# Optimization experiments

Measured on AMD Instinct MI355X. Metric: run time of the kernel, lower is better.

Reference implementation:

```python
"""Four layers of an interleaved hybrid streaming-encoder trunk (chunk-causal, CHUNK = 64 frames).

Layer i uses token mixer (i mod 3) alone, then the channel mixer:
  0: chunked attention over a 9-chunk key band with a learned clipped relative-position bias (QK-norm)
  1: DSA-style sparse attention: a lightweight indexer picks top-k chunk-causal keys, which are gathered (QK-norm + rotary)
  2: stick-breaking attention (no softmax, no positions), strictly causal, swept in 128-query blocks
Channel mixer: gated MLP with a causal depthwise conv (width 3) between the up-projection and the SiLU gate.
Input  x: (BATCH, SEQ, D_MODEL) float32.  Output: (BATCH, SEQ, D_MODEL).
"""
import jax, jax.numpy as jnp
from jax import lax

D_MODEL = 1024
BATCH = 8
SEQ = 4096
DEPTH = 4

CHUNK = 64
N_MIXERS = 3
N_HEADS = 16
HEAD_DIM = D_MODEL // N_HEADS
LEFT_CHUNKS = 8
BAND = (LEFT_CHUNKS + 1) * CHUNK
MAX_REL = 256
N_REL = 2 * MAX_REL + 1
IDX_HEADS = 8
IDX_DIM = 64
TOPK_MAX = 256
B_QBLOCK = 32
B_SPLITS = (D_MODEL, 2 * D_MODEL, 3 * D_MODEL,
            3 * D_MODEL + IDX_HEADS * IDX_DIM,
            3 * D_MODEL + IDX_HEADS * IDX_DIM + IDX_DIM)
B_PROJ = 3 * D_MODEL + IDX_HEADS * IDX_DIM + IDX_DIM + IDX_HEADS
C_QBLOCK = 128
D_FF = 2816
CONV_W = 3
ROPE_THETA = 10000.0
EPS = 1e-6
N_A = (DEPTH + 2) // 3
N_B = (DEPTH + 1) // 3
N_C = DEPTH // 3


def rmsnorm(x, g):
    xf = x.astype(jnp.float32)
    y = xf * lax.rsqrt(jnp.mean(xf * xf, axis=-1, keepdims=True) + EPS)
    return (y * g.astype(jnp.float32)).astype(x.dtype)


def rope_tables(seq, dim):
    inv = ROPE_THETA ** (-jnp.arange(0, dim, 2, dtype=jnp.float32) / dim)
    ang = jnp.arange(seq, dtype=jnp.float32)[:, None] * inv[None, :]
    return jnp.cos(ang)[:, None, :], jnp.sin(ang)[:, None, :]


def rope(x, cos, sin):
    half = x.shape[-1] // 2
    c = cos.astype(x.dtype)
    s = sin.astype(x.dtype)
    x1, x2 = x[..., :half], x[..., half:]
    return jnp.concatenate([x1 * c - x2 * s, x2 * c + x1 * s], axis=-1)


def mixer_chunk_relbias(h, w_qkv, q_norm, k_norm, rel_bias, w_o):
    bsz, seq, _ = h.shape
    n_chunks = seq // CHUNK
    pad = LEFT_CHUNKS * CHUNK
    q, k, v = jnp.split((h @ w_qkv).reshape(bsz, seq, 3, N_HEADS, HEAD_DIM), 3, axis=2)
    q = rmsnorm(q[:, :, 0], q_norm)
    k = rmsnorm(k[:, :, 0], k_norm)
    v = v[:, :, 0]
    kp = jnp.pad(k, ((0, 0), (pad, 0), (0, 0), (0, 0)))
    vp = jnp.pad(v, ((0, 0), (pad, 0), (0, 0), (0, 0)))
    rel = jnp.clip(jnp.arange(CHUNK)[:, None] - jnp.arange(BAND)[None, :] + pad,
                   -MAX_REL, MAX_REL) + MAX_REL
    bias = rel_bias.astype(jnp.float32)[:, rel]
    scale = HEAD_DIM ** -0.5
    qc = q.reshape(bsz, n_chunks, CHUNK, N_HEADS, HEAD_DIM).swapaxes(0, 1)

    def one_chunk(args):
        c, q_blk = args
        k_band = lax.dynamic_slice_in_dim(kp, c * CHUNK, BAND, axis=1)
        v_band = lax.dynamic_slice_in_dim(vp, c * CHUNK, BAND, axis=1)
        s = jnp.einsum('bqhd,bkhd->bhqk', q_blk, k_band).astype(jnp.float32) * scale + bias
        valid = (c * CHUNK - pad + jnp.arange(BAND)) >= 0
        s = jnp.where(valid[None, None, None, :], s, -jnp.inf)
        p = jax.nn.softmax(s, axis=-1).astype(v_band.dtype)
        return jnp.einsum('bhqk,bkhd->bqhd', p, v_band)

    o = lax.map(one_chunk, (jnp.arange(n_chunks), qc))
    o = o.swapaxes(0, 1).reshape(bsz, seq, D_MODEL)
    return o @ w_o


def mixer_indexed_sparse(h, w_in, q_norm, k_norm, w_o, cos, sin):
    bsz, seq, _ = h.shape
    q, k, v, qi, ki, wi = jnp.split(h @ w_in, B_SPLITS, axis=-1)
    q = rope(rmsnorm(q.reshape(bsz, seq, N_HEADS, HEAD_DIM), q_norm), cos, sin)
    k = rope(rmsnorm(k.reshape(bsz, seq, N_HEADS, HEAD_DIM), k_norm), cos, sin)
    v = v.reshape(bsz, seq, N_HEADS, HEAD_DIM)
    qi = rope(qi.reshape(bsz, seq, IDX_HEADS, IDX_DIM), cos, sin)
    ki = rope(ki.reshape(bsz, seq, 1, IDX_DIM), cos, sin)[:, :, 0]
    wi = wi.astype(jnp.float32) * IDX_HEADS ** -0.5
    topk = min(TOPK_MAX, seq // 4)
    n_blk = seq // B_QBLOCK
    key_pos = jnp.arange(seq)
    scale = HEAD_DIM ** -0.5

    def to_blocks(a):
        return a.reshape(bsz, n_blk, B_QBLOCK, *a.shape[2:]).swapaxes(0, 1)

    def one_block(args):
        blk, q_b, qi_b, wi_b = args
        t = blk * B_QBLOCK + jnp.arange(B_QBLOCK)
        limit = (t // CHUNK + 1) * CHUNK
        logits = jnp.einsum('bqhd,bsd->bqhs', qi_b, ki).astype(jnp.float32) * IDX_DIM ** -0.5
        score = jnp.einsum('bqh,bqhs->bqs', wi_b, jax.nn.relu(logits))
        adm = key_pos[None, :] < limit[:, None]
        score = jnp.where(adm[None], score, -jnp.inf)
        _, idx = lax.top_k(score, topk)
        sel_ok = idx < limit[None, :, None]
        k_sel = jax.vmap(lambda kb, ib: kb[ib])(k, idx)
        v_sel = jax.vmap(lambda vb, ib: vb[ib])(v, idx)
        s = jnp.einsum('bqhd,bqkhd->bhqk', q_b, k_sel).astype(jnp.float32) * scale
        s = jnp.where(sel_ok[:, None], s, -jnp.inf)
        p = jax.nn.softmax(s, axis=-1).astype(v_sel.dtype)
        return jnp.einsum('bhqk,bqkhd->bqhd', p, v_sel)

    o = lax.map(one_block, (jnp.arange(n_blk), to_blocks(q), to_blocks(qi), to_blocks(wi)))
    o = o.swapaxes(0, 1).reshape(bsz, seq, D_MODEL)
    return o @ w_o


def mixer_stick_breaking(h, w_qkv, w_o):
    bsz, seq, _ = h.shape
    q, k, v = jnp.split((h @ w_qkv).reshape(bsz, seq, 3, N_HEADS, HEAD_DIM), 3, axis=2)
    q, k, v = q[:, :, 0], k[:, :, 0], v[:, :, 0]
    n_blk = seq // C_QBLOCK
    key_pos = jnp.arange(seq)
    scale = HEAD_DIM ** -0.5
    qb = q.reshape(bsz, n_blk, C_QBLOCK, N_HEADS, HEAD_DIM).swapaxes(0, 1)

    def one_block(args):
        blk, q_b = args
        t = blk * C_QBLOCK + jnp.arange(C_QBLOCK)
        z = jnp.einsum('bqhd,bshd->bhqs', q_b, k).astype(jnp.float32) * scale
        causal = (key_pos[None, :] < t[:, None])[None, None]
        log_beta = jax.nn.log_sigmoid(z)
        log_keep = jnp.where(causal, jax.nn.log_sigmoid(-z), 0.0)
        rev = lax.cumsum(log_keep, axis=3, reverse=True)
        after = jnp.concatenate([rev[..., 1:], jnp.zeros_like(rev[..., :1])], axis=-1)
        a = jnp.where(causal, jnp.exp(log_beta + after), 0.0)
        return jnp.einsum('bhqs,bshd->bqhd', a.astype(v.dtype), v)

    o = lax.map(one_block, (jnp.arange(n_blk), qb))
    o = o.swapaxes(0, 1).reshape(bsz, seq, D_MODEL)
    return o @ w_o


def conv_ffn(h, w_in, conv_w, conv_b, w_down):
    seq = h.shape[1]
    a = h @ w_in
    ap = jnp.pad(a, ((0, 0), (CONV_W - 1, 0), (0, 0)))
    c = conv_b + sum(ap[:, i:i + seq] * conv_w[i] for i in range(CONV_W))
    g, u = jnp.split(c, 2, axis=-1)
    return (jax.nn.silu(g) * u) @ w_down


def setup_inputs(seed: int = 0) -> dict:
    key = jax.random.key(seed)
    ks = jax.random.split(key, 20)
    f32 = jnp.float32
    D = D_MODEL

    def w(k, shape, fan_in):
        return jax.random.normal(k, shape, f32) * fan_in ** -0.5

    def gain(k, shape):
        return 1.0 + 0.1 * jax.random.normal(k, shape, f32)

    return {
        "x": jax.random.normal(ks[0], (BATCH, SEQ, D), f32),
        "norm1_g": gain(ks[1], (DEPTH, D)),
        "norm2_g": gain(ks[2], (DEPTH, D)),
        "a_w_qkv": w(ks[3], (N_A, D, 3 * D), D),
        "a_q_norm": gain(ks[4], (N_A, HEAD_DIM)),
        "a_k_norm": gain(ks[5], (N_A, HEAD_DIM)),
        "a_rel_bias": 0.1 * jax.random.normal(ks[6], (N_A, N_HEADS, N_REL), f32),
        "a_w_o": w(ks[7], (N_A, D, D), D),
        "b_w_in": w(ks[8], (N_B, D, B_PROJ), D),
        "b_q_norm": gain(ks[9], (N_B, HEAD_DIM)),
        "b_k_norm": gain(ks[10], (N_B, HEAD_DIM)),
        "b_w_o": w(ks[11], (N_B, D, D), D),
        "c_w_qkv": w(ks[12], (N_C, D, 3 * D), D),
        "c_w_o": w(ks[13], (N_C, D, D), D),
        "ffn_w_in": w(ks[14], (DEPTH, D, 2 * D_FF), D),
        "ffn_conv_w": w(ks[15], (DEPTH, CONV_W, 2 * D_FF), CONV_W),
        "ffn_conv_b": 0.01 * jax.random.normal(ks[16], (DEPTH, 2 * D_FF), f32),
        "ffn_w_down": w(ks[17], (DEPTH, D_FF, D), D_FF),
    }


def reference(x, norm1_g, norm2_g, a_w_qkv, a_q_norm, a_k_norm, a_rel_bias, a_w_o,
              b_w_in, b_q_norm, b_k_norm, b_w_o, c_w_qkv, c_w_o,
              ffn_w_in, ffn_conv_w, ffn_conv_b, ffn_w_down):
    seq = x.shape[1]
    cos, sin = rope_tables(seq, HEAD_DIM)
    ia = ib = ic = 0
    for layer in range(DEPTH):
        h = rmsnorm(x, norm1_g[layer])
        kind = layer % N_MIXERS
        if kind == 0:
            y = mixer_chunk_relbias(h, a_w_qkv[ia], a_q_norm[ia], a_k_norm[ia], a_rel_bias[ia], a_w_o[ia])
            ia += 1
        elif kind == 1:
            y = mixer_indexed_sparse(h, b_w_in[ib], b_q_norm[ib], b_k_norm[ib], b_w_o[ib], cos, sin)
            ib += 1
        else:
            y = mixer_stick_breaking(h, c_w_qkv[ic], c_w_o[ic])
            ic += 1
        x = x + y
        h = rmsnorm(x, norm2_g[layer])
        x = x + conv_ffn(h, ffn_w_in[layer], ffn_conv_w[layer], ffn_conv_b[layer], ffn_w_down[layer])
    return x
```

## Files before the change

kernel.hip:

```cpp
#include <hip/hip_runtime.h>
#include <hip/hip_cooperative_groups.h>
#include <cstdio>
#include <cstdint>
namespace cg = cooperative_groups;
namespace pg8 {
#define PG8_LAS __attribute__((address_space(3)))
typedef unsigned short bf16_t;
typedef short bf16x8 __attribute__((ext_vector_type(8)));
typedef float f32x4 __attribute__((ext_vector_type(4)));
typedef unsigned u32x4 __attribute__((ext_vector_type(4)));
constexpr int BM = 256, BK = 64, HALF = 128, HTB = HALF * BK * 2  , STAGE_BYTES = 8 * HTB, NXCD = 8, WGM = 8;

__host__ __device__ __forceinline__ int lds_byte(int r, int c) { const int st = (r >> 4) * 2 + (c >> 5), rr = r & 15, cc = c & 31, ob = rr * 64 + cc * 2; return st * 1024 + (ob ^ (((ob >> 9) & 1) << 5)); }
__host__ __device__ __forceinline__ void stage_rc(int b, int& R, int& C) { const int st = b / 1024, sb = b % 1024, swz = sb ^ (((sb >> 9) & 1) << 5); R = (st >> 1) * 16 + swz / 64; C = (st & 1) * 32 + (swz % 64) / 2; }
__host__ __device__ __forceinline__ int perm32(int rho) { const int n = rho >> 4, i = rho & 15; return 8 * (i >> 2) + 4 * n + (i & 3); }

struct Unit { int pm, pn; };
struct Gemm { const bf16_t* A; const bf16_t* Bt; int M, N, K; };

struct StaticOrder {
    int nM, nN, nwg, G, c;
    __host__ __device__ void init(int M, int N, int G_, int c_) { nM = M / BM; nN = N / BM; nwg = nM * nN; G = G_; c = c_; }
    __host__ __device__ bool next(int i, Unit& u) const {
        const long L = (long)i * G + c; if (L >= nwg) return false;
// ... 337 lines not shown
            PG8_WAIT_V(8); PG8_WAIT_L(0); PG8_BAR; PG8_MMA(1, 0, At, B0); PG8_MMA(1, 1, At, B1); PG8_BAR; PG8_SCHED;
            } else {
            PG8_LDB(B0, 0, 0); PG8_SCHED; PG8_LDA(At, 0, 0); PG8_STAGE(PG8_SA(1, 1), a1 + hstep, voffA);
            PG8_WAIT_L(8); PG8_BAR; PG8_WAIT_L(0); PG8_MMA(0, 0, At, B0); PG8_BAR; PG8_SCHED;
            PG8_LDB(B1, 0, 1); PG8_STAGE(PG8_SB(0, 0), b2, voffB);
            PG8_BAR; PG8_WAIT_L(0); PG8_MMA(0, 1, At, B1); PG8_BAR;
            PG8_LDA(At, 0, 1); PG8_STAGE(PG8_SA(0, 0), a2, voffA);
            PG8_BAR; PG8_WAIT_L(0); PG8_MMA(1, 0, At, B0); PG8_BAR; PG8_SCHED;
            PG8_STAGE(PG8_SB(0, 1), b2 + hstep, voffB);
            PG8_WAIT_V(6); PG8_BAR; PG8_MMA(1, 1, At, B1); PG8_BAR;
            PG8_LDB(B0, 1, 0); PG8_SCHED; PG8_LDA(At, 1, 0); PG8_STAGE(PG8_SA(0, 1), a2 + hstep, voffA);
            PG8_WAIT_L(8); PG8_BAR; PG8_WAIT_L(0); PG8_MMA(0, 0, At, B0); PG8_BAR; PG8_SCHED;
            PG8_LDB(B1, 1, 1); PG8_STAGE(PG8_SB(1, 0), b3, voffB);
            PG8_BAR; PG8_WAIT_L(0); PG8_MMA(0, 1, At, B1); PG8_BAR;
            PG8_LDA(At, 1, 1); PG8_STAGE(PG8_SA(1, 0), a3, voffA);
            PG8_BAR; PG8_WAIT_L(0); PG8_MMA(1, 0, At, B0); PG8_BAR; PG8_SCHED;
            PG8_STAGE(PG8_SB(1, 1), b3 + hstep, voffB);
            PG8_WAIT_V(6); PG8_BAR; PG8_MMA(1, 1, At, B1); PG8_BAR;
            }
        }
        if constexpr (ALIGN_EPI) { if (wr == 0) PG8_BAR; }
        if constexpr (!Epi::AFTER_DRAIN) { E(acc, cur, wr, wc, fr, fq); S.done(cur); }
        if (!has_next) break;
#pragma unroll
        for (int a = 0; a < 2; ++a)
#pragma unroll
            for (int b = 0; b < 2; ++b)
#pragma unroll
                for (int m = 0; m < 4; ++m)
#pragma unroll
                    for (int n = 0; n < 2; ++n) acc[a][b][m][n] = (f32x4){0.f, 0.f, 0.f, 0.f};
        cur = nxt; cA = nA; cB = nB; ++ui;
        if constexpr (ALIGN_EPI) { if (wr == 1) PG8_BAR; }
    }
    PG8_WAIT_V(0);
    if constexpr (!ALIGN_EPI) { if (wr == 0) PG8_BAR; }
    PG8_BAR;
    if constexpr (Epi::AFTER_DRAIN) { E.fused(acc, cur, wr, wc, fr, fq, lds, wid, lane); S.done(cur); }
#undef PG8_SA
#undef PG8_SB
#undef PG8_STAGE
#undef PG8_LDA
#undef PG8_LDB
#undef PG8_MMA
#undef PG8_WAIT_V
#undef PG8_WAIT_L
#undef PG8_BAR
#undef PG8_SCHED
}
}
constexpr int SEQ = 4096, NB = 8, DM = 1024, NH = 16, HD = 64, MTOK = NB * SEQ, DFF = 2816, NFF2 = 2 * DFF, DEPTH = 4;
constexpr int NQK_A = 2048, NQK_B = 2816;
constexpr int MHALF = MTOK / 2;
constexpr int NTHREADS = 512, NWAVES = 8;
constexpr float LOG2E = 1.4426950408889634f;
constexpr size_t MiB = 1u << 20;
constexpr size_t WS_CTL = 0, CTL_BYTES = 64 * 1024;
constexpr size_t WS_ROPE = 1 * MiB;
constexpr size_t WS_SSQ = 128 * 1024;
constexpr size_t WS_W = 2 * MiB, W_LAYER = 26 * MiB, WL_QK = 0, WL_V = 5632 * 1024, WL_O = WL_V + 2 * MiB, WL_IN = WL_O + 2 * MiB, WL_D = WL_IN + 11 * MiB;
constexpr size_t WS_XN = 106 * MiB, WS_OB = 170 * MiB, WS_SCR = WS_XN;
constexpr size_t WS_QO = 234 * MiB, WS_K = 298 * MiB, WS_VT = 362 * MiB, WS_QI = 426 * MiB, WS_KI = 458 * MiB, WS_WI = 462 * MiB, WS_MASK = 463 * MiB;
constexpr size_t WS_HM = 234 * MiB, WS_EF = 410 * MiB, WS_EL = 416 * MiB, WS_END = 498 * MiB;
static_assert(WL_D + (size_t)DM * DFF * 2 <= W_LAYER, "weights per layer");
static_assert(WS_W + DEPTH * W_LAYER <= WS_XN && WS_MASK + 16 * MiB <= WS_END && WS_HM + (size_t)MTOK * DFF * 2 <= WS_EF && WS_EF + (size_t)256 * NFF2 * 4 <= WS_EL && WS_EL + (size_t)256 * NFF2 * 4 <= WS_END, "ws map");

#define LAS __attribute__((address_space(3)))
typedef unsigned short bf16;
typedef short bf16x8 __attribute__((ext_vector_type(8)));
typedef float f32x4 __attribute__((ext_vector_type(4)));
typedef float f32x16 __attribute__((ext_vector_type(16)));
typedef unsigned u32x4 __attribute__((ext_vector_type(4)));
typedef unsigned u32x2 __attribute__((ext_vector_type(2)));
typedef float f32x2_t __attribute__((ext_vector_type(2))); typedef __bf16 bf16x2_t __attribute__((ext_vector_type(2)));
__device__ __forceinline__ unsigned cvtpk(float lo, float hi) { f32x2_t v = {lo, hi}; bf16x2_t b = __builtin_convertvector(v, bf16x2_t); return __builtin_bit_cast(unsigned, b); }
__device__ __forceinline__ float bf2f(unsigned short h) { return __uint_as_float((unsigned)h << 16); }
__device__ __forceinline__ float wave_sum(float v) {
#pragma unroll
    for (int o = 1; o < 64; o <<= 1) v += __shfl_xor(v, o);
    return v;
}
__device__ __forceinline__ unsigned wave_sum_u32(unsigned v) {
    v += (unsigned)__builtin_amdgcn_update_dpp(0, (int)v, 0x111, 0xf, 0xf, true);
    v += (unsigned)__builtin_amdgcn_update_dpp(0, (int)v, 0x112, 0xf, 0xf, true);
    v += (unsigned)__builtin_amdgcn_update_dpp(0, (int)v, 0x114, 0xf, 0xf, true);
    v += (unsigned)__builtin_amdgcn_update_dpp(0, (int)v, 0x118, 0xf, 0xf, true);
    v += (unsigned)__builtin_amdgcn_update_dpp(0, (int)v, 0x142, 0xa, 0xf, true);
    v += (unsigned)__builtin_amdgcn_update_dpp(0, (int)v, 0x143, 0xc, 0xf, true);
    return (unsigned)__builtin_amdgcn_readlane((int)v, 63);
}
__device__ __forceinline__ int lane_id() { unsigned ones = ~0u; asm volatile("" : "+s"(ones)); return (int)__builtin_amdgcn_mbcnt_hi(ones, __builtin_amdgcn_mbcnt_lo(ones, 0u)); }
__device__ __forceinline__ int pi_row(int i) { return (i & ~12) | ((i & 4) << 1) | ((i & 8) >> 1); }

struct Params {
    const float* x; const float* norm1_g; const float* norm2_g;
    const float* a_w_qkv; const float* a_q_norm; const float* a_k_norm; const float* a_rel_bias; const float* a_w_o;
    const float* b_w_in; const float* b_q_norm; const float* b_k_norm; const float* b_w_o;
    const float* c_w_qkv; const float* c_w_o;
    const float* ffn_w_in; const float* ffn_conv_w; const float* ffn_conv_b; const float* ffn_w_down;
    float* out; unsigned char* ws;
};

__device__ __forceinline__ void transpose_item(const float* W, int K, int ldw, int src_col0, int nvalid, bf16* WT, int dst_row0, int perm, const float* gk, LAS float* scr, int item, int lane) {
    const int kblks = K / 64, nb = item / kblks, kb = item % kblks, k0 = 64 * kb, n0 = 32 * nb;
    const int nn = n0 + (lane & 31); const bool ok = nn < nvalid;
    float wv[32];
#pragma unroll
    for (int i = 0; i < 32; ++i) { const int kk = 2 * i + (lane >> 5); wv[i] = ok ? W[(size_t)(k0 + kk) * ldw + src_col0 + nn] : 0.f; }
    if (gk) {
#pragma unroll
        for (int i = 0; i < 32; ++i) wv[i] *= gk[k0 + 2 * i + (lane >> 5)];
    }
#pragma unroll
    for (int i = 0; i < 32; ++i) { const int kk = 2 * i + (lane >> 5); scr[kk * 33 + (lane & 31)] = wv[i]; }
    asm volatile("s_waitcnt lgkmcnt(0)" ::: "memory");
    int L = dst_row0 + n0;
    if (perm == 1) { const int l = L & 255; L = (L & ~255) | (((l >> 5) & 1) * 128 + (l >> 6) * 32); }
    else if (perm == 2) { const int hb = L >= DFF ? 1 : 0, c = L - hb * DFF; L = (c >> 7) * 256 + hb * 128 + (c & 127); }
// ... 108 lines not shown
            softmax_step(p0, p1, m, l, o0, o1);
            pv_tile(o0, o1, Vt + (size_t)h * HD * MTOK, key0, p0, p1, r32, hi);
        }
        l += __shfl_xor(l, 32);
        store_o(O, qrow, h, o0, o1, 1.0f / l, hi);
    }
}
__device__ __forceinline__ void attnC_phase(const bf16* Q, const bf16* K, const bf16* Vt, bf16* O, int vw, int nvw, int tid) {
    const int lane = tid & 63, r32 = lane & 31, hi = lane >> 5;
    for (int u = vw; u < NB * NH * 128; u += nvw) {
        int bh, qb; attn_unit_of(u, bh, qb); const int b = bh >> 4, h = bh & 15;
        const size_t qrow = (size_t)b * SEQ + qb * 32 + r32; const int t = qb * 32 + r32;
        bf16x8 qr[4]; load_q(qr, Q, qrow, h, hi);
        f32x16 o0 = (f32x16){}, o1 = (f32x16){}; float R = 0.f;
        for (int kt = qb >> 1; kt >= 0; --kt) {
            const size_t key0 = (size_t)b * SEQ + (size_t)kt * 64;
            f32x16 p0, p1; qk_tile(p0, p1, K + h * HD, key0, DM, qr, r32, hi);
            const int kb = kt * 64 + 8 * hi;
            float lk[32], lb[32];
#pragma unroll
            for (int e = 0; e < 32; ++e) { const int r = e & 15, half = e >> 4; const float z = half ? p1[r] : p0[r];
                const int key = kb + 32 * half + 16 * (r >> 3) + (r & 7);
                const float sp = fmaxf(z, 0.f) + __builtin_amdgcn_logf(1.f + __builtin_amdgcn_exp2f(-fabsf(z)));
                const bool valid = key < t;
                lk[e] = valid ? -sp : 0.f; lb[e] = valid ? (z - sp) : -INFINITY; }
            float G[4], ex[32];
#pragma unroll
            for (int gi = 0; gi < 4; ++gi) { float run = 0.f;
#pragma unroll
                for (int i = 7; i >= 0; --i) { ex[gi * 8 + i] = run; run += lk[gi * 8 + i]; }
                G[gi] = run; }
            float Gp[4];
#pragma unroll
            for (int gi = 0; gi < 4; ++gi) Gp[gi] = __shfl_xor(G[gi], 32);
            float suf[4]; float run = 0.f;
#pragma unroll
            for (int gi = 3; gi >= 0; --gi) { suf[gi] = run + (hi == 0 ? Gp[gi] : 0.f); run += G[gi] + Gp[gi]; }
#pragma unroll
            for (int e = 0; e < 32; ++e) { const float a = __builtin_amdgcn_exp2f(lb[e] + R + suf[e >> 3] + ex[e]); if (e < 16) p0[e] = a; else p1[e - 16] = a; }
            R += run;
            pv_tile(o0, o1, Vt + (size_t)h * HD * MTOK, key0, p0, p1, r32, hi);
            if (__all(R < -300.f)) break;
        }
        store_o(O, qrow, h, o0, o1, 1.0f, hi);
    }
}
constexpr int TP = 144;
constexpr int TILE_B = 64 * TP, KVBUF_B = 2 * TILE_B;
constexpr int PAIR_B = 2 * KVBUF_B;
struct KVStage { u32x4 k, v; };
__device__ __forceinline__ void kv_issue(KVStage& st, const bf16* Kh, const bf16* Vth, size_t key0, int tid) {
    const int row = tid >> 3, ch = tid & 7;
    st.k = *(const u32x4*)(Kh + (key0 + row) * DM + ch * 8);
    st.v = *(const u32x4*)(Vth + (size_t)row * MTOK + key0 + ch * 8);
}
__device__ __forceinline__ void kv_write(const KVStage& st, LAS unsigned char* buf, int tid) {
    const int row = tid >> 3, ch = tid & 7;
    *(LAS u32x4*)(buf + row * TP + ch * 16) = st.k;
    *(LAS u32x4*)(buf + TILE_B + row * TP + ch * 16) = st.v;
}
template <bool INIT = true> __device__ __forceinline__ void qk_lds(f32x16& p0, f32x16& p1, const LAS unsigned char* buf, const bf16x8 (&qr)[4], int r32, int hi) {
    const LAS unsigned char* kp = buf + pi_row(r32) * TP + hi * 16;
    if (INIT) { p0 = (f32x16){}; p1 = (f32x16){}; }
#pragma unroll
    for (int d0 = 0; d0 < 4; ++d0) {
        const bf16x8 k0 = *(const LAS bf16x8*)(kp + d0 * 32), k1 = *(const LAS bf16x8*)(kp + 32 * TP + d0 * 32);
        p0 = MFMA32(k0, qr[d0], p0); p1 = MFMA32(k1, qr[d0], p1);
    }
}
__device__ __forceinline__ void pv_lds(f32x16& o0, f32x16& o1, const LAS unsigned char* buf, const f32x16& p0, const f32x16& p1, int r32, int hi) {
    const LAS unsigned char* vp = buf + TILE_B + r32 * TP + hi * 16;
#pragma unroll
    for (int half = 0; half < 2; ++half)
#pragma unroll
        for (int s = 0; s < 2; ++s) {
            const f32x16& p = half ? p1 : p0;
            u32x4 w; w.x = cvtpk(p[8 * s + 0], p[8 * s + 1]); w.y = cvtpk(p[8 * s + 2], p[8 * s + 3]); w.z = cvtpk(p[8 * s + 4], p[8 * s + 5]); w.w = cvtpk(p[8 * s + 6], p[8 * s + 7]);
            const bf16x8 pf = __builtin_bit_cast(bf16x8, w);
            const bf16x8 v0 = *(const LAS bf16x8*)(vp + half * 64 + s * 32), v1 = *(const LAS bf16x8*)(vp + 32 * TP + half * 64 + s * 32);
            o0 = MFMA32(v0, pf, o0); o1 = MFMA32(v1, pf, o1);
        }
}
#define WG_BARRIER_L() do { asm volatile("s_waitcnt lgkmcnt(0)" ::: "memory"); __builtin_amdgcn_s_barrier(); asm volatile("" ::: "memory"); } while (0)
#define WG_BARRIER() do { asm volatile("s_waitcnt vmcnt(0) lgkmcnt(0)" ::: "memory"); __builtin_amdgcn_s_barrier(); asm volatile("" ::: "memory"); } while (0)
__device__ __forceinline__ void blk_unit_of(int u, int& bh, int& ub) { bh = u >> 4; ub = u & 15; if ((u >> 8) & 1) ub = 15 - ub; }

template <bool FIXED> __device__ __forceinline__ void attnA_blk(const bf16* Q, const bf16* K, const bf16* Vt, bf16* O, const float* rel_bias, float ref, LAS unsigned char* lds, int vcu, int G, int tid) {
    LAS float* biasL = (LAS float*)(lds + 2 * PAIR_B);
    for (int i = tid; i < 16 * 513; i += NTHREADS) biasL[(i / 513) * 516 + (i % 513)] = rel_bias[i] * LOG2E - (FIXED ? ref : 0.f);
    __syncthreads();
    const int lane = tid & 63, r32 = lane & 31, hi = lane >> 5, wid = __builtin_amdgcn_readfirstlane(tid >> 6);
#pragma unroll 1
    for (int u = vcu; u < NB * NH * 16; u += G) {
        int bh, ub; blk_unit_of(u, bh, ub); const int b = bh >> 4, h = bh & 15, qb = ub * 8 + wid, c = qb >> 1, qh = qb & 1;
        const size_t qrow = (size_t)b * SEQ + qb * 32 + r32;
        bf16x8 qr[4]; load_q(qr, Q, qrow, h, hi);
        f32x16 o0 = (f32x16){}, o1 = (f32x16){}; float m = -1e30f, l = 0.f;
        const LAS float* bl = biasL + h * 516;
        const bf16* Kh = K + h * HD; const bf16* Vth = Vt + (size_t)h * HD * MTOK;
        const int c0 = ub * 4, t_lo = c0 >= 8 ? c0 - 8 : 0, t_hi = c0 + 3;
        const size_t kbase = (size_t)b * SEQ; const int ntl = t_hi - t_lo + 1;
        KVStage sa, sb;
        kv_issue(sa, Kh, Vth, kbase + (size_t)t_lo * 64, tid); kv_issue(sb, Kh, Vth, kbase + (size_t)(t_lo + 1) * 64, tid);
        kv_write(sa, lds, tid); kv_write(sb, lds + KVBUF_B, tid); WG_BARRIER();
#define ATT_PAIR(IT) do { const int it_ = (IT); LAS unsigned char* pb = lds + ((it_ >> 1) & 1) * PAIR_B; \
            if (it_ + 2 < ntl) { kv_issue(sa, Kh, Vth, kbase + (size_t)(t_lo + it_ + 2) * 64, tid); kv_issue(sb, Kh, Vth, kbase + (size_t)(t_lo + it_ + 3) * 64, tid); } \
            { const int t = t_lo + it_; LAS unsigned char* buf = pb; ATT_COMPUTE } \
            { const int t = t_lo + it_ + 1; LAS unsigned char* buf = pb + KVBUF_B; ATT_COMPUTE } \
            if (it_ + 2 < ntl) { LAS unsigned char* nb = lds + (((it_ >> 1) + 1) & 1) * PAIR_B; kv_write(sa, nb, tid); kv_write(sb, nb + KVBUF_B, tid); } \
            WG_BARRIER(); } while (0)
#define ATT_COMPUTE             if (t >= c - 8 && t <= c) { \
                const int kt = t - c + 8; \
                f32x16 p0, p1; \
                if (kt > 4) { \
                    const LAS float* bp = bl + ((8 - kt) * 64 + qh * 32 + r32 - 8 * hi + 256); \
_Pragma("unroll") \
                    for (int r = 0; r < 16; ++r) { p0[r] = bp[-(16 * (r >> 3) + (r & 7))]; p1[r] = bp[-(16 * (r >> 3) + (r & 7)) - 32]; } \
                } else if (kt == 4) { \
                    const int base = 4 * 64 + qh * 32 + r32 - 8 * hi; \
_Pragma("unroll") \
                    for (int r = 0; r < 16; ++r) { const int d0 = base - (16 * (r >> 3) + (r & 7)); const int d1 = d0 - 32; \
                        p0[r] = bl[(d0 < 256 ? d0 : 256) + 256]; p1[r] = bl[(d1 < 256 ? d1 : 256) + 256]; } \
                } else { const float bc = bl[512]; \
_Pragma("unroll") \
                    for (int r = 0; r < 16; ++r) { p0[r] = bc; p1[r] = bc; } } \
                qk_lds<false>(p0, p1, buf, qr, r32, hi); \
                if (FIXED) { float sacc = 0.f; \
_Pragma("unroll") \
                    for (int r = 0; r < 16; ++r) { p0[r] = __builtin_amdgcn_exp2f(p0[r]); p1[r] = __builtin_amdgcn_exp2f(p1[r]); sacc += p0[r] + p1[r]; } \
                    l += sacc; \
                } else softmax_step(p0, p1, m, l, o0, o1); \
                pv_lds(o0, o1, buf, p0, p1, r32, hi); \
            }
#pragma unroll 1
        for (int it = 0; it < ntl; it += 2) ATT_PAIR(it);
#undef ATT_COMPUTE
        l += __shfl_xor(l, 32);
        store_o(O, qrow, h, o0, o1, 1.0f / l, hi);
    }
}
template <bool FIXED> __device__ __forceinline__ void attnB_blk(const bf16* Q, const bf16* K, const bf16* Vt, bf16* O, const unsigned long long* MASK, float ref, LAS unsigned char* lds, int vcu, int G, int tid) {
    const int lane = tid & 63, r32 = lane & 31, hi = lane >> 5, wid = __builtin_amdgcn_readfirstlane(tid >> 6);
#pragma unroll 1
    for (int u = vcu; u < NB * NH * 16; u += G) {
        int bh, ub; blk_unit_of(u, bh, ub); const int b = bh >> 4, h = bh & 15, qb = ub * 8 + wid;
        const size_t qrow = (size_t)b * SEQ + qb * 32 + r32;
        bf16x8 qr[4]; load_q(qr, Q, qrow, h, hi);
        f32x16 o0 = (f32x16){}, o1 = (f32x16){}; float m = -1e30f, l = 0.f;
        const unsigned long long* mrow = MASK + qrow * 64;
        const int ntile = (qb >> 1) + 1, t_hi = ub * 4 + 3;
        const bf16* Kh = K + h * HD; const bf16* Vth = Vt + (size_t)h * HD * MTOK;
        const size_t kbase = (size_t)b * SEQ; const int ntl = t_hi + 1, t_lo = 0;
        KVStage sa, sb;
        kv_issue(sa, Kh, Vth, kbase, tid); kv_issue(sb, Kh, Vth, kbase + 64, tid);
        unsigned long long mw_next = mrow[0];
        kv_write(sa, lds, tid); kv_write(sb, lds + KVBUF_B, tid); WG_BARRIER();
#define ATT_COMPUTE const unsigned long long mw = mw_next; if (t + 1 < ntile) mw_next = mrow[t + 1]; \
            if (t < ntile) { \
 \
                const int n0 = (int)~((unsigned)mw >> (8 * hi)), n1 = (int)~((unsigned)(mw >> 32) >> (8 * hi)); \
                f32x16 p0, p1; \
_Pragma("unroll") \
                for (int r = 0; r < 16; ++r) { const int bit = 16 * (r >> 3) + (r & 7); \
                    const float i0 = __int_as_float(__builtin_amdgcn_sbfe(n0, bit, 1) & (int)0xFF800000), i1 = __int_as_float(__builtin_amdgcn_sbfe(n1, bit, 1) & (int)0xFF800000); \
                    p0[r] = FIXED ? i0 - ref : i0; p1[r] = FIXED ? i1 - ref : i1; } \
                qk_lds<false>(p0, p1, buf, qr, r32, hi); \
                if (FIXED) { float sacc = 0.f; \
_Pragma("unroll") \
                    for (int r = 0; r < 16; ++r) { p0[r] = __builtin_amdgcn_exp2f(p0[r]); p1[r] = __builtin_amdgcn_exp2f(p1[r]); sacc += p0[r] + p1[r]; } \
                    l += sacc; \
                } else softmax_step(p0, p1, m, l, o0, o1); \
                pv_lds(o0, o1, buf, p0, p1, r32, hi); \
            }
#pragma unroll 1
        for (int it = 0; it < ntl; it += 2) ATT_PAIR(it);
#undef ATT_COMPUTE
        l += __shfl_xor(l, 32);
        store_o(O, qrow, h, o0, o1, 1.0f / l, hi);
    }
}
__device__ __forceinline__ void attnC_blk(const bf16* Q, const bf16* K, const bf16* Vt, bf16* O, LAS unsigned char* lds, int vcu, int G, int tid) {
    const int lane = tid & 63, r32 = lane & 31, hi = lane >> 5, wid = __builtin_amdgcn_readfirstlane(tid >> 6);
    LAS unsigned* flags = (LAS unsigned*)(lds + 2 * KVBUF_B);
#pragma unroll 1
    for (int u = vcu; u < NB * NH * 16; u += G) {
        int bh, ub; blk_unit_of(u, bh, ub); const int b = bh >> 4, h = bh & 15, qb = ub * 8 + wid;
        const size_t qrow = (size_t)b * SEQ + qb * 32 + r32; const int tq = qb * 32 + r32;
        bf16x8 qr[4]; load_q(qr, Q, qrow, h, hi);
        f32x16 o0 = (f32x16){}, o1 = (f32x16){}; float R = 0.f; bool done = false;
        const int t_hi = ub * 4 + 3, t_me = qb >> 1;
        const bf16* Kh = K + h * HD; const bf16* Vth = Vt + (size_t)h * HD * MTOK;
        KVStage st; kv_issue(st, Kh, Vth, (size_t)b * SEQ + (size_t)t_hi * 64, tid); kv_write(st, lds, tid); WG_BARRIER();
#pragma unroll 1
        for (int t = t_hi, it = 0; t >= 0; --t, ++it) {
            LAS unsigned char* buf = lds + (it & 1) * KVBUF_B;
            if (t > 0) kv_issue(st, Kh, Vth, (size_t)b * SEQ + (size_t)(t - 1) * 64, tid);
            if (t <= t_me && !done) {
                f32x16 p0, p1; qk_lds(p0, p1, buf, qr, r32, hi);
                const int kb = t * 64 + 8 * hi;
                const bool diag = (t == t_me);
                float lk[32], lb[32];
#pragma unroll
                for (int e = 0; e < 32; ++e) { const int r = e & 15, half = e >> 4; const float z = half ? p1[r] : p0[r];
                    const float sp = __builtin_amdgcn_logf(1.f + __builtin_amdgcn_exp2f(fminf(z, 80.f)));
                    lk[e] = -sp; lb[e] = z - sp; }
                if (diag) {
#pragma unroll
                    for (int e = 0; e < 32; ++e) { const int r = e & 15, half = e >> 4; const int key = kb + 32 * half + 16 * (r >> 3) + (r & 7);
                        const bool valid = key < tq; lk[e] = valid ? lk[e] : 0.f; lb[e] = valid ? lb[e] : -INFINITY; }
                }
                float Gs[4], ex[32];
#pragma unroll
                for (int gi = 0; gi < 4; ++gi) { float run = 0.f;
#pragma unroll
                    for (int i = 7; i >= 0; --i) { ex[gi * 8 + i] = run; run += lk[gi * 8 + i]; }
                    Gs[gi] = run; }
                float Gp[4];
#pragma unroll
                for (int gi = 0; gi < 4; ++gi) Gp[gi] = __shfl_xor(Gs[gi], 32);
                float suf[4]; float run = 0.f;
#pragma unroll
                for (int gi = 3; gi >= 0; --gi) { suf[gi] = R + run + (hi == 0 ? Gp[gi] : 0.f); run += Gs[gi] + Gp[gi]; }
#pragma unroll
                for (int e = 0; e < 32; ++e) { const float a = __builtin_amdgcn_exp2f(lb[e] + (suf[e >> 3] + ex[e])); if (e < 16) p0[e] = a; else p1[e - 16] = a; }
                R += run;
                pv_lds(o0, o1, buf, p0, p1, r32, hi);
                done = __all(R < -300.f);
            }
            if (lane == 0) flags[(it & 1) * 8 + wid] = (done || t == 0) ? 0u : 1u;
            if (t > 0) kv_write(st, lds + ((it + 1) & 1) * KVBUF_B, tid);
            WG_BARRIER();
            unsigned any = 0u;
#pragma unroll
            for (int w = 0; w < 8; ++w) any |= flags[(it & 1) * 8 + w];
            if (any == 0u) break;
        }
        store_o(O, qrow, h, o0, o1, 1.0f, hi);
        WG_BARRIER();
    }
}
#define XB_TMO      128
#define XB_XCNT(j)  (256  + 64 * (j))
#define XB_XSUB(j)  (1280 + 64 * (j))
#define XB_XGEN(j)  (2304 + 64 * (j))
// ... 286 lines not shown
#define WI WSL(float, WS_WI)
#define MASK WSL(unsigned long long, WS_MASK)
#define SSQ WSL(float, WS_SSQ)
#define OB WSL(bf16, WS_OB)
#define DUMMY1 p.out
#define DUMMY2 p.out
#define EF WSL(float, WS_EF)
#define EL WSL(float, WS_EL)
#define HM WSL(bf16, WS_HM)
#define SCR p.out
    LAS float* PART = (LAS float*)(lds + 131072 + 1024);
    {
        LAS float* scr = (LAS float*)(lds + wave * 16384);
        for (int it = gw; it < DEPTH * ITEMS_PER_LAYER; it += ngw) {
            const int l = it / ITEMS_PER_LAYER; int r = it % ITEMS_PER_LAYER; const int kind = l % 3, li = l / 3;
            unsigned char* wl = ws + WS_W + (size_t)l * W_LAYER;
            const float* wqkv = kind == 0 ? p.a_w_qkv + (size_t)li * DM * 3072 : (kind == 1 ? p.b_w_in : p.c_w_qkv);
            const int ldq = kind == 1 ? 3656 : 3072;
            const float* g1 = p.norm1_g + (size_t)l * DM; const float* g2 = p.norm2_g + (size_t)l * DM;
            const float* wo = kind == 0 ? p.a_w_o + (size_t)li * DM * DM : (kind == 1 ? p.b_w_o : p.c_w_o);
            if (r < 1024) { transpose_item(wqkv, DM, ldq, 0, 2048, (bf16*)(wl + WL_QK), 0, 1, g1, scr, r, lane); continue; } r -= 1024;
            if (r < 384) { if (kind == 1) transpose_item(wqkv, DM, ldq, 3072, 584, (bf16*)(wl + WL_QK), 2048, 1, g1, scr, r, lane); continue; } r -= 384;
            if (r < 512) { transpose_item(wqkv, DM, ldq, 2048, 1024, (bf16*)(wl + WL_V), 0, 0, g1, scr, r, lane); continue; } r -= 512;
            if (r < 512) { transpose_item(wo, DM, DM, 0, 1024, (bf16*)(wl + WL_O), 0, 0, nullptr, scr, r, lane); continue; } r -= 512;
            if (r < 2816) { transpose_item(p.ffn_w_in + (size_t)l * DM * NFF2, DM, NFF2, 0, NFF2, (bf16*)(wl + WL_IN), 0, 2, g2, scr, r, lane); continue; } r -= 2816;
            transpose_item(p.ffn_w_down + (size_t)l * DFF * DM, DFF, DM, 0, DM, (bf16*)(wl + WL_D), 0, 0, nullptr, scr, r, lane);
        }
        for (int i = gtid; i < SEQ * 32; i += ngt) {
            const int pos = i >> 5, x = i & 31;
            const float inv = exp2f(-(float)x * (13.287712379549449f / 32.0f));
            const float ang = (float)pos * inv;
            const double rev = (double)ang * 0.15915494309189535; const float fr = (float)(rev - floor(rev));
            ROPE[i] = (f32x2_t){__builtin_amdgcn_cosf(fr), __builtin_amdgcn_sinf(fr)};
        }
        for (int m = gw; m < MTOK; m += ngw) xb_row(p.x + (size_t)m * DM, XN + (size_t)m * DM, SSQ + (size_t)m * 4, lane);
    }
    grid.sync();

    for (int l = 0; l < DEPTH; ++l) {
        const int kind = l % 3, li = l / 3;
        unsigned char* wl = ws + WS_W + (size_t)l * W_LAYER;
        const bf16* WQK = (const bf16*)(wl + WL_QK); const bf16* WV = (const bf16*)(wl + WL_V); const bf16* WO = (const bf16*)(wl + WL_O);
        const bf16* WIN = (const bf16*)(wl + WL_IN); const bf16* WD = (const bf16*)(wl + WL_D);
        for (int rep_ = 0; rep_ < PROBE_REP(0); ++rep_) {
        {
            pg8::Gemm g{XN, WQK, MTOK, kind == 1 ? NQK_B : NQK_A, DM}; pg8::StaticOrder S; S.init(MTOK, g.N, G, bx);
            pg8::EpiQKV E{kind, QO, KB, QI, KI, WI, kind == 1 ? p.b_q_norm : p.a_q_norm + li * HD, kind == 1 ? p.b_k_norm : p.a_k_norm + li * HD, (const pg8::f32x2v*)ROPE, 0.125f * LOG2E, 0.35355339059327373f * 0.125f, SSQ};
#ifndef NO_QKV
            pg8::gemm_phase<pg8::EpiQKV, pg8::StaticOrder, true, true>(lds, g, S, E, wave);
#endif
        }
        {
            pg8::Gemm g{WV, XN, DM, MTOK, DM}; pg8::StaticOrder S; S.init(DM, MTOK, G, bx);
            pg8::EpiVt E{VT, MTOK, SSQ};
            pg8::gemm_phase<pg8::EpiVt, pg8::StaticOrder, true, true>(lds, g, S, E, wave);
        }
        }
        GRID_SYNC();
#ifndef NO_A
        for (int rep_ = 0; rep_ < PROBE_REP(1); ++rep_)
        if (kind == 0) { FRESH_TID(t_); const float* gq_ = p.a_q_norm + li * HD; const float* gk_ = p.a_k_norm + li * HD; const float* rb_ = p.a_rel_bias + (size_t)li * NH * 513;
            float mq = 0.f, mk = 0.f, bmax = -1e30f, bmin = 1e30f;
            for (int i = 0; i < HD; ++i) { mq = fmaxf(mq, fabsf(gq_[i])); mk = fmaxf(mk, fabsf(gk_[i])); }
            for (int i = (t_ & 63); i < NH * 513; i += 64) { const float v = rb_[i] * LOG2E; bmax = fmaxf(bmax, v); bmin = fminf(bmin, v); }
#pragma unroll
            for (int o = 1; o < 64; o <<= 1) { bmax = fmaxf(bmax, __shfl_xor(bmax, o)); bmin = fminf(bmin, __shfl_xor(bmin, o)); }
            const float qk2 = 8.2f * mq * mk * LOG2E, ref = qk2 + bmax;
            if (__builtin_amdgcn_readfirstlane(ref - (bmin - qk2) <= 100.f ? 1 : 0)) attnA_blk<true>(QO, KB, VT, OB, rb_, ref, lds, vcu, G, t_);
            else attnA_blk<false>(QO, KB, VT, OB, rb_, 0.f, lds, vcu, G, t_); }
#endif
        if (kind == 1) {
#ifndef NO_B1
            for (int rep_ = 0; rep_ < PROBE_REP(2); ++rep_)
            { FRESH_TID(t_); b1_phase(QI, KI, WI, SCR + (size_t)bx * 32 * 4096, MASK, lds, vcu, G, t_); }
#endif
            GRID_SYNC();
#ifndef NO_B2
            for (int rep_ = 0; rep_ < PROBE_REP(3); ++rep_)
            { FRESH_TID(t_); float mq = 0.f, mk = 0.f;
              for (int i = 0; i < HD; ++i) { mq = fmaxf(mq, fabsf(p.b_q_norm[i])); mk = fmaxf(mk, fabsf(p.b_k_norm[i])); }
              const float ref = 8.2f * mq * mk * LOG2E;
              if (__builtin_amdgcn_readfirstlane(ref <= 50.f ? 1 : 0)) attnB_blk<true>(QO, KB, VT, OB, MASK, ref, lds, vcu, G, t_);
              else attnB_blk<false>(QO, KB, VT, OB, MASK, 0.f, lds, vcu, G, t_); }
#endif
        }
#ifndef NO_C
        for (int rep_ = 0; rep_ < PROBE_REP(4); ++rep_)
        if (kind == 2) { FRESH_TID(t_); attnC_blk(QO, KB, VT, OB, lds, vcu, G, t_); }
#endif
        GRID_SYNC();
        {
            pg8::Gemm g{OB, WO, MTOK, DM, DM}; pg8::StaticOrder S; S.init(MTOK, DM, G, bx);
            if (PROBE_REP(5) == 2) { pg8::EpiRes E0{l == 0 ? p.x : nullptr, XN, DUMMY1, DM, nullptr, SSQ, PART}; pg8::gemm_phase<pg8::EpiRes, pg8::StaticOrder, true, true>(lds, g, S, E0, wave); }
            pg8::EpiRes E{l == 0 ? p.x : nullptr, XN, nullptr, DM, XN, SSQ, PART};
            pg8::gemm_phase<pg8::EpiRes, pg8::StaticOrder, true, true>(lds, g, S, E, wave);
        }
        GRID_SYNC();
        {
            pg8::Gemm g{XN, WIN, MTOK, NFF2, DM}; pg8::StaticOrder S; S.init(MTOK, NFF2, G, bx);
            pg8::EpiFFN E{HM, p.ffn_conv_w + (size_t)l * 3 * NFF2, p.ffn_conv_b + (size_t)l * NFF2, EF, EL, (LAS pg8::f32x4*)(lds + 131072 + 1024), SSQ};
            for (int rep_ = 0; rep_ < PROBE_REP(7); ++rep_)
            pg8::gemm_phase<pg8::EpiFFN, pg8::StaticOrder, true, true>(lds, g, S, E, wave);
        }
        GRID_SYNC();
        {
            pg8::Gemm g{HM, WD, MTOK, DM, DFF}; pg8::StaticOrder S; S.init(MTOK, DM, G, bx);
            { FRESH_TID(t_); int lastpm = -1;
// ... 37 lines not shown
```

Before: 5.410 ms.

## Pad transposed V row stride and restructure sparse attention tile loop

Gives the transposed V buffer a padded row pitch (MTOK+2176) so that rows for different head dims no longer map to the same memory channels, and updates every consumer plus the V-GEMM epilogue to the new stride, shifting later workspace regions to make room. It also rewrites the indexed-sparse attention loop from a macro into an explicit pair-of-tiles loop with vectorised 128-bit mask loads, helper functions for mask init and exponentiation, and a prefetch issued before compute. Several probe macros (extra exp, repeated loops, extra barriers) are added but off by default. The padding costs a little extra workspace and makes the layout less regular.

```diff
diff --git a/kernel.hip b/kernel.hip
--- a/kernel.hip
+++ b/kernel.hip
@@ -413,6 +413,7 @@
 constexpr int SEQ = 4096, NB = 8, DM = 1024, NH = 16, HD = 64, MTOK = NB * SEQ, DFF = 2816, NFF2 = 2 * DFF, DEPTH = 4;
 constexpr int NQK_A = 2048, NQK_B = 2816;
 constexpr int MHALF = MTOK / 2;
+constexpr int VTP = MTOK + 2048 + 128;
 constexpr int NTHREADS = 512, NWAVES = 8;
 constexpr float LOG2E = 1.4426950408889634f;
 constexpr size_t MiB = 1u << 20;
@@ -421,10 +422,10 @@
 constexpr size_t WS_SSQ = 128 * 1024;
 constexpr size_t WS_W = 2 * MiB, W_LAYER = 26 * MiB, WL_QK = 0, WL_V = 5632 * 1024, WL_O = WL_V + 2 * MiB, WL_IN = WL_O + 2 * MiB, WL_D = WL_IN + 11 * MiB;
 constexpr size_t WS_XN = 106 * MiB, WS_OB = 170 * MiB, WS_SCR = WS_XN;
-constexpr size_t WS_QO = 234 * MiB, WS_K = 298 * MiB, WS_VT = 362 * MiB, WS_QI = 426 * MiB, WS_KI = 458 * MiB, WS_WI = 462 * MiB, WS_MASK = 463 * MiB;
+constexpr size_t WS_QO = 234 * MiB, WS_K = 298 * MiB, WS_VT = 362 * MiB, WS_QI = 431 * MiB, WS_KI = 463 * MiB, WS_WI = 467 * MiB, WS_MASK = 468 * MiB;
 constexpr size_t WS_HM = 234 * MiB, WS_EF = 410 * MiB, WS_EL = 416 * MiB, WS_END = 498 * MiB;
 static_assert(WL_D + (size_t)DM * DFF * 2 <= W_LAYER, "weights per layer");
-static_assert(WS_W + DEPTH * W_LAYER <= WS_XN && WS_MASK + 16 * MiB <= WS_END && WS_HM + (size_t)MTOK * DFF * 2 <= WS_EF && WS_EF + (size_t)256 * NFF2 * 4 <= WS_EL && WS_EL + (size_t)256 * NFF2 * 4 <= WS_END, "ws map");
+static_assert(WS_VT + (size_t)DM * VTP * 2 <= WS_QI && WS_W + DEPTH * W_LAYER <= WS_XN && WS_MASK + 16 * MiB <= WS_END && WS_HM + (size_t)MTOK * DFF * 2 <= WS_EF && WS_EF + (size_t)256 * NFF2 * 4 <= WS_EL && WS_EL + (size_t)256 * NFF2 * 4 <= WS_END, "ws map");
 
 #define LAS __attribute__((address_space(3)))
 typedef unsigned short bf16;
@@ -639,7 +640,7 @@
 __device__ __forceinline__ void kv_issue(KVStage& st, const bf16* Kh, const bf16* Vth, size_t key0, int tid) {
     const int row = tid >> 3, ch = tid & 7;
     st.k = *(const u32x4*)(Kh + (key0 + row) * DM + ch * 8);
-    st.v = *(const u32x4*)(Vth + (size_t)row * MTOK + key0 + ch * 8);
+    st.v = *(const u32x4*)(Vth + (size_t)row * VTP + key0 + ch * 8);
 }
 __device__ __forceinline__ void kv_write(const KVStage& st, LAS unsigned char* buf, int tid) {
     const int row = tid >> 3, ch = tid & 7;
@@ -684,7 +685,7 @@
         bf16x8 qr[4]; load_q(qr, Q, qrow, h, hi);
         f32x16 o0 = (f32x16){}, o1 = (f32x16){}; float m = -1e30f, l = 0.f;
         const LAS float* bl = biasL + h * 516;
-        const bf16* Kh = K + h * HD; const bf16* Vth = Vt + (size_t)h * HD * MTOK;
+        const bf16* Kh = K + h * HD; const bf16* Vth = Vt + (size_t)h * HD * VTP;
         const int c0 = ub * 4, t_lo = c0 >= 8 ? c0 - 8 : 0, t_hi = c0 + 3;
         const size_t kbase = (size_t)b * SEQ; const int ntl = t_hi - t_lo + 1;
         KVStage sa, sb;
@@ -726,6 +727,22 @@
         store_o(O, qrow, h, o0, o1, 1.0f / l, hi);
     }
 }
+__device__ __forceinline__ void b_mask_init(f32x16& p0, f32x16& p1, unsigned long long mw, int hi, float ref) {
+    const int n0 = (int)~((unsigned)mw >> (8 * hi)), n1 = (int)~((unsigned)(mw >> 32) >> (8 * hi));
+#pragma unroll
+    for (int r = 0; r < 16; ++r) { const int bit = 16 * (r >> 3) + (r & 7);
+        p0[r] = __int_as_float(__builtin_amdgcn_sbfe(n0, bit, 1) & (int)0xFF800000) - ref; p1[r] = __int_as_float(__builtin_amdgcn_sbfe(n1, bit, 1) & (int)0xFF800000) - ref; }
+}
+__device__ __forceinline__ float exp_tile(f32x16& p0, f32x16& p1) {
+    float sacc = 0.f;
+#pragma unroll
+    for (int r = 0; r < 16; ++r) { p0[r] = __builtin_amdgcn_exp2f(p0[r]); p1[r] = __builtin_amdgcn_exp2f(p1[r]);
+#ifdef PB2_EXPX
+        p0[r] = __builtin_amdgcn_exp2f(__builtin_amdgcn_logf(p0[r])); p1[r] = __builtin_amdgcn_exp2f(__builtin_amdgcn_logf(p1[r]));
+#endif
+        sacc += p0[r] + p1[r]; }
+    return sacc;
+}
 template <bool FIXED> __device__ __forceinline__ void attnB_blk(const bf16* Q, const bf16* K, const bf16* Vt, bf16* O, const unsigned long long* MASK, float ref, LAS unsigned char* lds, int vcu, int G, int tid) {
     const int lane = tid & 63, r32 = lane & 31, hi = lane >> 5, wid = __builtin_amdgcn_readfirstlane(tid >> 6);
 #pragma unroll 1
@@ -734,34 +751,46 @@
         const size_t qrow = (size_t)b * SEQ + qb * 32 + r32;
         bf16x8 qr[4]; load_q(qr, Q, qrow, h, hi);
         f32x16 o0 = (f32x16){}, o1 = (f32x16){}; float m = -1e30f, l = 0.f;
-        const unsigned long long* mrow = MASK + qrow * 64;
+        const u32x4* mrow2 = (const u32x4*)(MASK + qrow * 64);
         const int ntile = (qb >> 1) + 1, t_hi = ub * 4 + 3;
-        const bf16* Kh = K + h * HD; const bf16* Vth = Vt + (size_t)h * HD * MTOK;
-        const size_t kbase = (size_t)b * SEQ; const int ntl = t_hi + 1, t_lo = 0;
+        const bf16* Kh = K + h * HD; const bf16* Vth = Vt + (size_t)h * HD * VTP;
+        const size_t kbase = (size_t)b * SEQ; const int ntl = t_hi + 1;
+#ifndef PB2_LOOPX
+#define PB2_LOOPX 1
+#endif
+        for (int rep2 = 0; rep2 < PB2_LOOPX; ++rep2) {
         KVStage sa, sb;
         kv_issue(sa, Kh, Vth, kbase, tid); kv_issue(sb, Kh, Vth, kbase + 64, tid);
-        unsigned long long mw_next = mrow[0];
+        u32x4 mnext = mrow2[0];
         kv_write(sa, lds, tid); kv_write(sb, lds + KVBUF_B, tid); WG_BARRIER();
-#define ATT_COMPUTE const unsigned long long mw = mw_next; if (t + 1 < ntile) mw_next = mrow[t + 1]; \
-            if (t < ntile) { \
- \
-                const int n0 = (int)~((unsigned)mw >> (8 * hi)), n1 = (int)~((unsigned)(mw >> 32) >> (8 * hi)); \
-                f32x16 p0, p1; \
-_Pragma("unroll") \
-                for (int r = 0; r < 16; ++r) { const int bit = 16 * (r >> 3) + (r & 7); \
-                    const float i0 = __int_as_float(__builtin_amdgcn_sbfe(n0, bit, 1) & (int)0xFF800000), i1 = __int_as_float(__builtin_amdgcn_sbfe(n1, bit, 1) & (int)0xFF800000); \
-                    p0[r] = FIXED ? i0 - ref : i0; p1[r] = FIXED ? i1 - ref : i1; } \
-                qk_lds<false>(p0, p1, buf, qr, r32, hi); \
-                if (FIXED) { float sacc = 0.f; \
-_Pragma("unroll") \
-                    for (int r = 0; r < 16; ++r) { p0[r] = __builtin_amdgcn_exp2f(p0[r]); p1[r] = __builtin_amdgcn_exp2f(p1[r]); sacc += p0[r] + p1[r]; } \
-                    l += sacc; \
-                } else softmax_step(p0, p1, m, l, o0, o1); \
-                pv_lds(o0, o1, buf, p0, p1, r32, hi); \
+#pragma unroll 1
+        for (int it = 0; it < ntl; it += 2) {
+            LAS unsigned char* pb = lds + ((it >> 1) & 1) * PAIR_B;
+            u32x4 mcur = mnext; asm volatile("" : "+v"(mcur));
+            if (it + 2 < ntl) { kv_issue(sa, Kh, Vth, kbase + (size_t)(it + 2) * 64, tid); kv_issue(sb, Kh, Vth, kbase + (size_t)(it + 3) * 64, tid); }
+            if (it + 2 < ntile) mnext = mrow2[(it >> 1) + 1];
+            const unsigned long long ma = (it < ntile) ? ((unsigned long long)mcur.y << 32 | mcur.x) : 0ull, mb = (it + 1 < ntile) ? ((unsigned long long)mcur.w << 32 | mcur.z) : 0ull;
+#pragma unroll
+            for (int k = 0; k < 2; ++k) {
+                if (it + k < ntile) {
+                    LAS unsigned char* buf = pb + k * KVBUF_B;
+                    f32x16 p0, p1; b_mask_init(p0, p1, k ? mb : ma, hi, FIXED ? ref : 0.f);
+                    qk_lds<false>(p0, p1, buf, qr, r32, hi);
+                    if (FIXED) l += exp_tile(p0, p1); else softmax_step(p0, p1, m, l, o0, o1);
+                    pv_lds(o0, o1, buf, p0, p1, r32, hi);
+                }
             }
-#pragma unroll 1
-        for (int it = 0; it < ntl; it += 2) ATT_PAIR(it);
-#undef ATT_COMPUTE
+            if (it + 2 < ntl) { LAS unsigned char* nb = lds + (((it >> 1) + 1) & 1) * PAIR_B; kv_write(sa, nb, tid); kv_write(sb, nb + KVBUF_B, tid);
+#ifdef PB2_STAGEX
+                kv_issue(sa, Kh, Vth, kbase + (size_t)(it + 2) * 64, tid); kv_issue(sb, Kh, Vth, kbase + (size_t)(it + 3) * 64, tid); kv_write(sa, nb, tid); kv_write(sb, nb + KVBUF_B, tid);
+#endif
+            }
+            WG_BARRIER();
+#ifdef PB2_BARX
+            WG_BARRIER(); WG_BARRIER();
+#endif
+        }
+        }
         l += __shfl_xor(l, 32);
         store_o(O, qrow, h, o0, o1, 1.0f / l, hi);
     }
@@ -776,7 +805,7 @@
         bf16x8 qr[4]; load_q(qr, Q, qrow, h, hi);
         f32x16 o0 = (f32x16){}, o1 = (f32x16){}; float R = 0.f; bool done = false;
         const int t_hi = ub * 4 + 3, t_me = qb >> 1;
-        const bf16* Kh = K + h * HD; const bf16* Vth = Vt + (size_t)h * HD * MTOK;
+        const bf16* Kh = K + h * HD; const bf16* Vth = Vt + (size_t)h * HD * VTP;
         KVStage st; kv_issue(st, Kh, Vth, (size_t)b * SEQ + (size_t)t_hi * 64, tid); kv_write(st, lds, tid); WG_BARRIER();
 #pragma unroll 1
         for (int t = t_hi, it = 0; t >= 0; --t, ++it) {
@@ -1169,7 +1198,7 @@
         }
         {
             pg8::Gemm g{WV, XN, DM, MTOK, DM}; pg8::StaticOrder S; S.init(DM, MTOK, G, bx);
-            pg8::EpiVt E{VT, MTOK, SSQ};
+            pg8::EpiVt E{VT, VTP, SSQ};
             pg8::gemm_phase<pg8::EpiVt, pg8::StaticOrder, true, true>(lds, g, S, E, wave);
         }
         }
```

After: 5.353 ms. About the same (-1.1%).
